# Kernel optimization log

Hardware: AMD Instinct MI355X
Metric: run time of the kernel (lower is better)

## Reference

```python
import math
import jax, jax.numpy as jnp
from jax import lax
import numpy as np


D_MODEL = 1024
BATCH = 8
SEQ = 4096
DEPTH = 2
DEC_BATCH = 16
DEC_SEQ = 4096

GRID_W = 64
QBLK = 128
N_MEM = 256
EPS = 1e-6
ROPE_THETA = 10000.0
A_HEADS = 8
A_KV_HEADS = 2
A_GROUP = A_HEADS // A_KV_HEADS
A_DIM = 64
B_HEADS = 4
B_DIM = 64
B_VDIM = 2 * B_DIM
A_Q = A_HEADS * A_DIM
A_KV = A_KV_HEADS * A_DIM
B_QK = B_HEADS * 2 * B_DIM
B_V = B_HEADS * B_VDIM
EVEN_IN = A_Q + 2 * A_KV + 2 * B_QK + B_V
EVEN_MIX = A_HEADS * A_DIM + B_HEADS * B_VDIM
C_HEADS = 16
C_Q_RANK = 384
C_KV_RANK = 256
C_NOPE = 64
C_ROPE = 32
C_VDIM = 64
ODD_IN = C_Q_RANK + C_KV_RANK + C_ROPE
C_MIX = C_HEADS * C_VDIM
X_HEADS = 4
X_DIM = D_MODEL // X_HEADS
D_FF = ((-(-8 * D_MODEL // 3) + 255) // 256) * 256
N_EVEN = (DEPTH + 1) // 2
N_ODD = DEPTH // 2


def rms_norm(x, g):
    xf = x.astype(jnp.float32)
    y = xf * lax.rsqrt(jnp.mean(xf * xf, axis=-1, keepdims=True) + EPS)
    return (y * g.astype(jnp.float32)).astype(x.dtype)


def rope(x, ang):
    extra = x.ndim - 3
    c = jnp.cos(ang).reshape(ang.shape[0], *([1] * extra), -1).astype(x.dtype)
    s = jnp.sin(ang).reshape(ang.shape[0], *([1] * extra), -1).astype(x.dtype)
    x2 = x.reshape(*x.shape[:-1], -1, 2)
    x0, x1 = x2[..., 0], x2[..., 1]
    return jnp.stack([x0 * c - x1 * s, x0 * s + x1 * c], axis=-1).reshape(x.shape)


def rope_freqs(n_pairs):
    return ROPE_THETA ** (-jnp.arange(n_pairs, dtype=jnp.float32) / n_pairs)


def axial_angles(S):
    rows = S // GRID_W
    r = jnp.repeat(jnp.arange(rows, dtype=jnp.float32), GRID_W)
    c = jnp.tile(jnp.arange(GRID_W, dtype=jnp.float32), rows)
    f = rope_freqs(A_DIM // 4)
    return jnp.concatenate([r[:, None] * f, c[:, None] * f], axis=-1)


def linear_angles(S, dim):
    t = jnp.arange(S, dtype=jnp.float32)
    return t[:, None] * rope_freqs(dim // 2)


def alibi_slopes(n):
    return jnp.asarray(2.0 ** (-8.0 * np.arange(1, n + 1) / n), dtype=jnp.float32)


def query_block_sweep(fn, qs, S):
    nb = S // QBLK
    xs = tuple(jnp.swapaxes(q.reshape(q.shape[0], nb, QBLK, *q.shape[2:]), 0, 1) for q in qs)
    starts = jnp.arange(nb, dtype=jnp.int32) * QBLK
    out = lax.map(lambda a: fn(*a[0], a[1]), (xs, starts))
    return jnp.swapaxes(out, 0, 1).reshape(qs[0].shape[0], S, *out.shape[3:])


def gqa_axial(qa, ka, va, gq, gk, ang):
    B, S = qa.shape[:2]
    q = rope(rms_norm(qa.reshape(B, S, A_KV_HEADS, A_GROUP, A_DIM), gq), ang)
    k = rope(rms_norm(ka.reshape(B, S, A_KV_HEADS, A_DIM), gk), ang)
    v = va.reshape(B, S, A_KV_HEADS, A_DIM)
    scale = A_DIM ** -0.5

    def blk(qb, start):
        s = jnp.einsum('bqhgd,bkhd->bhgqk', qb, k).astype(jnp.float32) * scale
        p = jax.nn.softmax(s, axis=-1).astype(v.dtype)
        return jnp.einsum('bhgqk,bkhd->bqhgd', p, v)

    o = query_block_sweep(blk, (q,), S)
    return o.reshape(B, S, A_HEADS * A_DIM)


def diff_attn(qb_in, kb_in, vb_in, lq1, lk1, lq2, lk2, g_sub, lam_init):
    B, S = qb_in.shape[:2]
    q = qb_in.reshape(B, S, B_HEADS, 2, B_DIM)
    k = kb_in.reshape(B, S, B_HEADS, 2, B_DIM)
    v = vb_in.reshape(B, S, B_HEADS, B_VDIM)
    f32 = jnp.float32
    lam = (jnp.exp(jnp.sum(lq1.astype(f32) * lk1.astype(f32)))
           - jnp.exp(jnp.sum(lq2.astype(f32) * lk2.astype(f32))) + lam_init)
    slopes = alibi_slopes(B_HEADS)
    kpos = jnp.arange(S, dtype=f32)
    scale = B_DIM ** -0.5

    def blk(qblk, start):
        s = jnp.einsum('bqhcd,bkhcd->bhcqk', qblk, k).astype(f32) * scale
        qpos = start.astype(f32) + jnp.arange(QBLK, dtype=f32)
        bias = -slopes[:, None, None] * jnp.abs(qpos[:, None] - kpos[None, :])
        p = jax.nn.softmax(s + bias[None, :, None], axis=-1)
        a = (p[:, :, 0] - lam * p[:, :, 1]).astype(v.dtype)
        return jnp.einsum('bhqk,bkhe->bqhe', a, v)

    o = query_block_sweep(blk, (q,), S)
    o = rms_norm(o, g_sub) * (1.0 - lam_init)
    return o.reshape(B, S, B_V)


def mla(h, w_in, g_q, g_kv, w_uq, w_ukv, ang):
    B, S = h.shape[:2]
    a = h @ w_in
    cq, ckv, kr = jnp.split(a, [C_Q_RANK, C_Q_RANK + C_KV_RANK], axis=-1)
    q = (rms_norm(cq, g_q) @ w_uq).reshape(B, S, C_HEADS, C_NOPE + C_ROPE)
    qn, qr = q[..., :C_NOPE], rope(q[..., C_NOPE:], ang)
    kv = (rms_norm(ckv, g_kv) @ w_ukv).reshape(B, S, C_HEADS, C_NOPE + C_VDIM)
    kn, v = kv[..., :C_NOPE], kv[..., C_NOPE:]
    kr = rope(kr, ang)
    scale = (C_NOPE + C_ROPE) ** -0.5

    def blk(qnb, qrb, start):
        s = (jnp.einsum('bqhd,bkhd->bhqk', qnb, kn)
             + jnp.einsum('bqhd,bkd->bhqk', qrb, kr)).astype(jnp.float32) * scale
        p = jax.nn.softmax(s, axis=-1).astype(v.dtype)
        return jnp.einsum('bhqk,bkhd->bqhd', p, v)

    o = query_block_sweep(blk, (qn, qr), S)
    return o.reshape(B, S, C_MIX)


def memory_cross_attn(h, mem_n, w_q, w_kv, w_o):
    B, S = h.shape[:2]
    M = mem_n.shape[1]
    q = (h @ w_q).reshape(B, S, X_HEADS, X_DIM)
    kv = (mem_n @ w_kv).reshape(B, M, 2, X_HEADS, X_DIM)
    s = jnp.einsum('bqhd,bkhd->bhqk', q, kv[:, :, 0]).astype(jnp.float32) * (X_DIM ** -0.5)
    p = jax.nn.softmax(s, axis=-1).astype(h.dtype)
    o = jnp.einsum('bhqk,bkhd->bqhd', p, kv[:, :, 1]).reshape(B, S, X_HEADS * X_DIM)
    return o @ w_o


def swiglu(h, w_gu, w_down):
    g, u = jnp.split(h @ w_gu, 2, axis=-1)
    return (jax.nn.silu(g) * u) @ w_down


def trunk(x, mem, norm_mix, e_w_in, e_q_norm, e_k_norm, e_lam_q1, e_lam_k1, e_lam_q2,
          e_lam_k2, e_subln, e_w_out, o_w_in, o_q_norm, o_kv_norm, o_w_uq, o_w_ukv,
          o_w_out, norm_cross, norm_mem, w_cq, w_ckv, w_co, norm_ffn, w_gu, w_down,
          final_norm):
    S = x.shape[1]
    ang_axial = axial_angles(S)
    ang_lin = linear_angles(S, C_ROPE)
    splits = [A_Q, A_Q + A_KV, A_Q + 2 * A_KV, A_Q + 2 * A_KV + B_QK, A_Q + 2 * A_KV + 2 * B_QK]
    for layer in range(DEPTH):
        h = rms_norm(x, norm_mix[layer])
        if layer % 2 == 0:
            e = layer // 2
            qa, ka, va, qb, kb, vb = jnp.split(h @ e_w_in[e], splits, axis=-1)
            oa = gqa_axial(qa, ka, va, e_q_norm[e], e_k_norm[e], ang_axial)
            lam_init = 0.8 - 0.6 * math.exp(-0.3 * layer)
            ob = diff_attn(qb, kb, vb, e_lam_q1[e], e_lam_k1[e], e_lam_q2[e], e_lam_k2[e],
                           e_subln[e], lam_init)
            x = x + jnp.concatenate([oa, ob], axis=-1) @ e_w_out[e]
        else:
            o = layer // 2
            x = x + mla(h, o_w_in[o], o_q_norm[o], o_kv_norm[o], o_w_uq[o], o_w_ukv[o],
                        ang_lin) @ o_w_out[o]
        x = x + memory_cross_attn(rms_norm(x, norm_cross[layer]), rms_norm(mem, norm_mem[layer]),
                                  w_cq[layer], w_ckv[layer], w_co[layer])
        x = x + swiglu(rms_norm(x, norm_ffn[layer]), w_gu[layer], w_down[layer])
    return rms_norm(x, final_norm)


def setup_inputs(seed: int = 0) -> dict:
    key = jax.random.key(seed)
    ks = jax.random.split(key, 32)
    f32 = jnp.float32

    def w(k, shape, fan_in):
        return jax.random.normal(k, shape, f32) * (fan_in ** -0.5)

    def gain(k, shape):
        return 1.0 + 0.02 * jax.random.normal(k, shape, f32)

    def small(k, shape):
        return 0.1 * jax.random.normal(k, shape, f32)

    D = D_MODEL
    return {
        'x_prompt': jax.random.normal(ks[0], (BATCH, SEQ, D), f32),
        'x_sample': jax.random.normal(ks[1], (DEC_BATCH, DEC_SEQ, D), f32),
        'mem_prompt': jax.random.normal(ks[2], (BATCH, N_MEM, D), f32),
        'mem_sample': jax.random.normal(ks[3], (DEC_BATCH, N_MEM, D), f32),
        'norm_mix': gain(ks[4], (DEPTH, D)),
        'e_w_in': w(ks[5], (N_EVEN, D, EVEN_IN), D),
        'e_q_norm': gain(ks[6], (N_EVEN, A_DIM)),
        'e_k_norm': gain(ks[7], (N_EVEN, A_DIM)),
        'e_lam_q1': small(ks[8], (N_EVEN, B_DIM)),
        'e_lam_k1': small(ks[9], (N_EVEN, B_DIM)),
        'e_lam_q2': small(ks[10], (N_EVEN, B_DIM)),
        'e_lam_k2': small(ks[11], (N_EVEN, B_DIM)),
        'e_subln': gain(ks[12], (N_EVEN, B_VDIM)),
        'e_w_out': w(ks[13], (N_EVEN, EVEN_MIX, D), EVEN_MIX),
        'o_w_in': w(ks[14], (N_ODD, D, ODD_IN), D),
        'o_q_norm': gain(ks[15], (N_ODD, C_Q_RANK)),
        'o_kv_norm': gain(ks[16], (N_ODD, C_KV_RANK)),
        'o_w_uq': w(ks[17], (N_ODD, C_Q_RANK, C_HEADS * (C_NOPE + C_ROPE)), C_Q_RANK),
        'o_w_ukv': w(ks[18], (N_ODD, C_KV_RANK, C_HEADS * (C_NOPE + C_VDIM)), C_KV_RANK),
        'o_w_out': w(ks[19], (N_ODD, C_MIX, D), C_MIX),
        'norm_cross': gain(ks[20], (DEPTH, D)),
        'norm_mem': gain(ks[21], (DEPTH, D)),
        'w_cq': w(ks[22], (DEPTH, D, X_HEADS * X_DIM), D),
        'w_ckv': w(ks[23], (DEPTH, D, 2 * X_HEADS * X_DIM), D),
        'w_co': w(ks[24], (DEPTH, X_HEADS * X_DIM, D), X_HEADS * X_DIM),
        'norm_ffn': gain(ks[25], (DEPTH, D)),
        'w_gu': w(ks[26], (DEPTH, D, 2 * D_FF), D),
        'w_down': w(ks[27], (DEPTH, D_FF, D), D_FF),
        'final_norm': gain(ks[28], (D,)),
    }


def reference(x_prompt, x_sample, mem_prompt, mem_sample, norm_mix, e_w_in, e_q_norm,
              e_k_norm, e_lam_q1, e_lam_k1, e_lam_q2, e_lam_k2, e_subln, e_w_out, o_w_in,
              o_q_norm, o_kv_norm, o_w_uq, o_w_ukv, o_w_out, norm_cross, norm_mem, w_cq,
              w_ckv, w_co, norm_ffn, w_gu, w_down, final_norm):
    y_prompt = trunk(x_prompt, mem_prompt, norm_mix, e_w_in, e_q_norm, e_k_norm, e_lam_q1,
                     e_lam_k1, e_lam_q2, e_lam_k2, e_subln, e_w_out, o_w_in, o_q_norm,
                     o_kv_norm, o_w_uq, o_w_ukv, o_w_out, norm_cross, norm_mem, w_cq, w_ckv,
                     w_co, norm_ffn, w_gu, w_down, final_norm)
    y_sample = trunk(x_sample, mem_sample, norm_mix, e_w_in, e_q_norm, e_k_norm, e_lam_q1,
                     e_lam_k1, e_lam_q2, e_lam_k2, e_subln, e_w_out, o_w_in, o_q_norm,
                     o_kv_norm, o_w_uq, o_w_ukv, o_w_out, norm_cross, norm_mem, w_cq, w_ckv,
                     w_co, norm_ffn, w_gu, w_down, final_norm)
    return (y_prompt, y_sample)
```

## Files before the change

### kernel.hip

```cpp
#include <hip/hip_runtime.h>
#include <hip/hip_cooperative_groups.h>
#include <cstdio>
#include <cstdint>
namespace cg = cooperative_groups;
#ifndef PROBE_GEMM
#define PROBE_GEMM 1
#endif
#ifndef PROBE_NORM
#define PROBE_NORM 1
#endif
#ifndef PROBE_CROSS
#define PROBE_CROSS 1
#endif
#ifndef PROBE_ATTN
#define PROBE_ATTN 1
#endif

typedef unsigned short bf16_t;
typedef short bf16x8 __attribute__((ext_vector_type(8)));
typedef float f32x16 __attribute__((ext_vector_type(16)));
typedef float f32x2 __attribute__((ext_vector_type(2)));
typedef unsigned u32x4 __attribute__((ext_vector_type(4)));
typedef float f32x4 __attribute__((ext_vector_type(4)));
typedef short s16x4 __attribute__((ext_vector_type(4)));
#define LDS_AS __attribute__((address_space(3)))
typedef __bf16 bf16x2_t __attribute__((ext_vector_type(2)));
#define DI __device__ __forceinline__
#define MFMA(a, b, c) __builtin_amdgcn_mfma_f32_32x32x16_bf16((a), (b), (c), 0, 0, 0)

constexpr int D = 1024, SEQ = 4096, NBATCH = 24, NB = 8  , NCHUNK = NBATCH / NB, TC = NB * SEQ;
constexpr int NMEM = 256, DFF = 2816, EVEN_IN = 2304, ODD_IN = 672, ODD_PAD = 768;
constexpr float EPS = 1e-6f, LOG2E = 1.4426950408889634f;
constexpr int THREADS = 512, NWAVE = THREADS / 64;
constexpr size_t LDS_BYTES = 131072;

constexpr size_t al(size_t x) { return (x + 255) & ~(size_t)255; }
constexpr size_t B_BAR = 0;
constexpr size_t W_EIN = 16384;
constexpr size_t W_EOUT = W_EIN + al((size_t)EVEN_IN * D * 2);
constexpr size_t W_OIN = W_EOUT + al((size_t)D * D * 2);
constexpr size_t W_UQ = W_OIN + al((size_t)ODD_PAD * D * 2);
constexpr size_t W_UKV = W_UQ + al((size_t)1536 * 384 * 2);
constexpr size_t W_OOUT = W_UKV + al((size_t)2048 * 256 * 2);
constexpr size_t W_CQ = W_OOUT + al((size_t)D * D * 2);
constexpr size_t W_CKV = W_CQ + 2 * al((size_t)D * D * 2);
constexpr size_t W_CO = W_CKV + 2 * al((size_t)2048 * D * 2);
constexpr size_t W_GU = W_CO + 2 * al((size_t)D * D * 2);
constexpr size_t W_DOWN = W_GU + 2 * al((size_t)2 * DFF * D * 2);
constexpr size_t T_AX = W_DOWN + 2 * al((size_t)D * DFF * 2);
constexpr size_t T_LIN = T_AX + al((size_t)SEQ * 32 * 8);
constexpr size_t B_MEMN = T_LIN + al((size_t)SEQ * 16 * 8);
constexpr size_t B_KX = B_MEMN + 2 * al((size_t)NBATCH * NMEM * D * 2);
constexpr size_t B_H = B_KX + 2 * al((size_t)NBATCH * NMEM * 2048 * 2);
constexpr size_t B_MIX = B_H + al((size_t)TC * D * 2);
constexpr size_t B_BIG = B_MIX + al((size_t)TC * D * 2);
constexpr size_t E_QKV = B_BIG;
constexpr size_t E_PARK = E_QKV + al((size_t)TC * EVEN_IN * 2);
constexpr size_t E_END = E_PARK + (size_t)256 * THREADS * 64 * 4;
constexpr size_t O_A = B_BIG;
constexpr size_t O_Q = O_A + al((size_t)TC * ODD_PAD * 2);
constexpr size_t O_KV = O_Q + al((size_t)TC * 1536 * 2);
constexpr size_t O_END = O_KV + al((size_t)TC * 2048 * 2);
constexpr size_t X_Q = B_BIG;
constexpr size_t F_ACT = B_BIG;

struct Params {
    const float* in[29];
    float* out;
    char* ws;
};

// ... 165 lines not shown
        unsigned* ptr = (unsigned*)(qkv + (size_t)tok * EVEN_IN + 512 + kvh * 64 + 2 * p);
        const unsigned u = *ptr;
        const float x0 = bflo(u), x1 = bfhi(u);
        float ss = x0 * x0 + x1 * x1;
#pragma unroll
        for (int o = 16; o >= 1; o >>= 1) ss += __shfl_xor(ss, o);
        const float rstd = rsqrtf(ss * (1.0f / 64) + EPS);
        const float y0 = x0 * rstd * gk[2 * p], y1 = x1 * rstd * gk[2 * p + 1];
        const float2 cs = ax[(tok & (SEQ - 1)) * 32 + p];
        *ptr = pack2(y0 * cs.x - y1 * cs.y, y0 * cs.y + y1 * cs.x);
    }
}
DI void prep_odd(bf16_t* __restrict__ a, const float* __restrict__ gq, const float* __restrict__ gkv, const float2* __restrict__ lin) {
    const int tid_ = otid(), lane = tid_ & 63, wv = blockIdx.x * NWAVE + (tid_ >> 6), nw = gridDim.x * NWAVE;
    for (int row = wv; row < TC; row += nw) {
        unsigned* base = (unsigned*)(a + (size_t)row * ODD_PAD);
        unsigned uq[3], uk[2]; float sq = 0.f, sk = 0.f;
#pragma unroll
        for (int i = 0; i < 3; ++i) { uq[i] = base[i * 64 + lane]; const float a0 = bflo(uq[i]), a1 = bfhi(uq[i]); sq += a0 * a0 + a1 * a1; }
#pragma unroll
        for (int i = 0; i < 2; ++i) { uk[i] = base[192 + i * 64 + lane]; const float a0 = bflo(uk[i]), a1 = bfhi(uk[i]); sk += a0 * a0 + a1 * a1; }
        sq = wave_sum(sq); sk = wave_sum(sk);
        const float rq = rsqrtf(sq * (1.0f / 384) + EPS), rk = rsqrtf(sk * (1.0f / 256) + EPS);
#pragma unroll
        for (int i = 0; i < 3; ++i) { const int c = (i * 64 + lane) * 2; base[i * 64 + lane] = pack2(bflo(uq[i]) * rq * gq[c], bfhi(uq[i]) * rq * gq[c + 1]); }
#pragma unroll
        for (int i = 0; i < 2; ++i) { const int c = (i * 64 + lane) * 2; base[192 + i * 64 + lane] = pack2(bflo(uk[i]) * rk * gkv[c], bfhi(uk[i]) * rk * gkv[c + 1]); }
        if (lane < 16) {
            const unsigned u = base[320 + lane];
            const float x0 = bflo(u), x1 = bfhi(u);
            const float2 cs = lin[(row & (SEQ - 1)) * 16 + lane];
            base[320 + lane] = pack2(x0 * cs.x - x1 * cs.y, x0 * cs.y + x1 * cs.x);
        }
    }
}

namespace pg8 {
constexpr int BM = 256, BK = 64, HALF = 128, HTB = HALF * BK * 2, NXCD = 8, WGM = 8;
DI int lds_byte(int r, int c) { const int st = (r >> 4) * 2 + (c >> 5), rr = r & 15, cc = c & 31, ob = rr * 64 + cc * 2; return st * 1024 + (ob ^ (((ob >> 9) & 1) << 5)); }
DI void stage_rc(int b, int& R, int& C) { const int st = b / 1024, sb = b % 1024, swz = sb ^ (((sb >> 9) & 1) << 5); R = (st >> 1) * 16 + swz / 64; C = (st & 1) * 32 + (swz % 64) / 2; }
DI int perm32(int rho) { const int n = rho >> 4, i = rho & 15; return 8 * (i >> 2) + 4 * n + (i & 3); }
struct Unit { int pm, pn; };
struct Gemm { const bf16_t* A; const bf16_t* Bt; int M, NT, K, lda; size_t hstepB, tstepB; };
struct StaticOrder {
    int nM, nN, nwg, G, c;
    DI void init(int M, int NT, int G_, int c_) { nM = M / BM; nN = NT; nwg = nM * nN; G = G_; c = c_; }
    DI bool next(int i, Unit& u) const {
        const long L = (long)i * G + c; if (L >= nwg) return false;
        int wgid = (int)L; { const int q = nwg / NXCD, r = nwg % NXCD, xcd = wgid % NXCD, off = wgid / NXCD; wgid = (xcd < r ? xcd * (q + 1) : r * (q + 1) + (xcd - r) * q) + off; }
        const int nig = WGM * nN, gid = wgid / nig, fm = gid * WGM, gsz = (nM - fm) < WGM ? (nM - fm) : WGM;
        u.pm = fm + ((wgid % nig) % gsz); u.pn = (wgid % nig) / gsz; return true;
    }
};
template <class Epi>
DI void gemm_phase(LDS_AS unsigned char* lds, const Gemm g, const Epi& E) {
    StaticOrder S; S.init(g.M, g.NT, gridDim.x, blockIdx.x);
    const int tid = otid(), wid = __builtin_amdgcn_readfirstlane(tid >> 6), lane = tid & 63, wr = wid >> 2, wc = wid & 3, fr = lane & 15, fq = lane >> 4;
    const int K = g.K, nt = K / BK;
    unsigned voffA[2], voffB[2];
#pragma unroll
    for (int i = 0; i < 2; ++i) { int R, C; stage_rc(tid * 16 + i * 8192, R, C); const int Rb = Epi::PERM ? ((R & ~31) + perm32(R & 31)) : R;
        voffA[i] = (unsigned)(R * g.lda + C) * 2u; voffB[i] = (unsigned)(Rb * K + C) * 2u; }
    const size_t kstep = (size_t)(BK * 2);
    const size_t hstepA = (size_t)HALF * g.lda * 2, tstepA = 2 * hstepA, hstepB = g.hstepB, tstepB = g.tstepB;
    const unsigned ldsw = (unsigned)wid * 1024u;
    const int aoff = lds_byte(wr * 64 + fr, fq * 8), boff = lds_byte(wc * 32 + fr, fq * 8);
// ... 110 lines not shown
                    const f32x4 v0 = acc[ai][bj][m][0], v1 = acc[ai][bj][m][1];
                    u32x4 w; w.x = pack2(v0[0], v0[1]); w.y = pack2(v0[2], v0[3]); w.z = pack2(v1[0], v1[1]); w.w = pack2(v1[2], v1[3]);
                    *(u32x4*)(rowp + bj * HALF) = w;
                }
            }
    }
};
struct EpiSwiglu {
    static constexpr bool PERM = true;
    bf16_t* act;
    DI void operator()(const f32x4 (&acc)[2][2][4][2], const Unit& u, int wr, int wc, int fr, int fq) const {
        const int row0 = u.pm * BM + wr * 64 + fr, col0 = u.pn * HALF + wc * 32 + 8 * fq;
#pragma unroll
        for (int ai = 0; ai < 2; ++ai)
#pragma unroll
            for (int m = 0; m < 4; ++m) {
                float v[8];
#pragma unroll
                for (int n = 0; n < 2; ++n)
#pragma unroll
                    for (int j = 0; j < 4; ++j) { const float gg = acc[ai][0][m][n][j], uu = acc[ai][1][m][n][j]; v[4 * n + j] = gg * uu * __builtin_amdgcn_rcpf(1.0f + __builtin_amdgcn_exp2f(-gg * LOG2E)); }
                u32x4 w; w.x = pack2(v[0], v[1]); w.y = pack2(v[2], v[3]); w.z = pack2(v[4], v[5]); w.w = pack2(v[6], v[7]);
                *(u32x4*)(act + (size_t)(row0 + ai * HALF + m * 16) * DFF + col0) = w;
            }
    }
};
}
DI pg8::Gemm mk_gemm(const bf16_t* A, int lda, const bf16_t* Bt, int M, int N, int K) { return pg8::Gemm{A, Bt, M, N / 256, K, lda, (size_t)128 * K * 2, (size_t)256 * K * 2}; }

template <int DQK, int DV, int KT, int QMODE, bool ALIBI, bool NOMAX>
DI void attn_core(const bf16_t* __restrict__ q, int ldq, const bf16_t* __restrict__ k, int ldk, const bf16_t* __restrict__ k2, int ldk2,
                  const bf16_t* __restrict__ v, int ldv, int nkeys, int qpos0, float qscale, float slope2,
                  const float* __restrict__ qg, const float2* __restrict__ tab, char* smem, f32x16 (&o)[DV / 32], float& lsum) {
    constexpr int KROW = DQK * 2 + 16, VROW = DV * 2 + 16, KBYTES = KT * KROW, VBYTES = KT * VROW;
    constexpr int KCPR = DQK / 8  , KTOT = KT * KCPR, NKC = (KTOT + THREADS - 1) / THREADS, VCPR = DV / 8, VTOT = KT * VCPR, NVC = (VTOT + THREADS - 1) / THREADS;
    constexpr int NST = KT / 32, NKS = DQK / 16, NDT = DV / 32;
    static_assert(2 * (KBYTES + VBYTES) <= (int)LDS_BYTES, "lds");
    const int tid = otid(), lane = tid & 63, w = tid >> 6, r = lane & 31, h = lane >> 5;
    const int qpos = qpos0 + 32 * w + r;
    bf16x8 qf[NKS];
    {
        const bf16_t* qrow = q + (size_t)(32 * w + r) * ldq + 8 * h;
        u32x4 raw[NKS];
#pragma unroll
        for (int s = 0; s < NKS; ++s) raw[s] = *(const u32x4*)(qrow + 16 * s);
        if (QMODE == 1) {
            float ss = 0.f;
#pragma unroll
            for (int s = 0; s < NKS; ++s) {
                const unsigned u[4] = {raw[s].x, raw[s].y, raw[s].z, raw[s].w};
#pragma unroll
                for (int j = 0; j < 4; ++j) { const float a0 = bflo(u[j]), a1 = bfhi(u[j]); ss += a0 * a0 + a1 * a1; }
            }
            ss += __shfl_xor(ss, 32);
            const float rstd = rsqrtf(ss * (1.0f / 64) + EPS) * qscale;
#pragma unroll
            for (int s = 0; s < NKS; ++s) {
                unsigned u[4] = {raw[s].x, raw[s].y, raw[s].z, raw[s].w};
#pragma unroll
                for (int j = 0; j < 4; ++j) {
                    const int d0 = 16 * s + 8 * h + 2 * j;
                    const float y0 = bflo(u[j]) * rstd * qg[d0], y1 = bfhi(u[j]) * rstd * qg[d0 + 1];
                    const float2 cs = tab[qpos * 32 + (d0 >> 1)];
                    u[j] = pack2(y0 * cs.x - y1 * cs.y, y0 * cs.y + y1 * cs.x);
                }
                raw[s] = u32x4{u[0], u[1], u[2], u[3]};
            }
// ... 31 lines not shown
    }
#define ATT_GLOADV(key0_)                                                                                             \
    {                                                                                                                 \
        _Pragma("unroll") for (int i = 0; i < NVC; ++i) {                                                             \
            const int cid = tid + THREADS * i, key = cid / VCPR, cc = cid - key * VCPR;                               \
            if (VTOT % THREADS == 0 || cid < VTOT) rv[i] = *(const u32x4*)(v + (size_t)((key0_) + key) * ldv + cc * 8); \
        }                                                                                                             \
    }
#define ATT_LSTOREK(buf_)                                                                                             \
    {                                                                                                                 \
        _Pragma("unroll") for (int i = 0; i < NKC; ++i) {                                                             \
            const int cid = tid + THREADS * i, key = cid / KCPR, cc = cid - key * KCPR;                               \
            if (KTOT % THREADS == 0 || cid < KTOT) *(u32x4*)(kbuf + (buf_) * KBYTES + key * KROW + cc * 16) = rk[i];  \
        }                                                                                                             \
    }
#define ATT_LSTOREV(buf_)                                                                                             \
    {                                                                                                                 \
        _Pragma("unroll") for (int i = 0; i < NVC; ++i) {                                                             \
            const int cid = tid + THREADS * i, key = cid / VCPR, cc = cid - key * VCPR;                               \
            if (VTOT % THREADS == 0 || cid < VTOT) *(u32x4*)(vbuf + (buf_) * VBYTES + key * VROW + cc * 16) = rv[i];  \
        }                                                                                                             \
    }
#define ATT_QK(buf_, X_)                                                                                              \
    {                                                                                                                 \
        const char* kb_ = kbuf + (buf_) * KBYTES + r * KROW + h * 16;                                                 \
        _Pragma("unroll") for (int st = 0; st < NST; ++st) {                                                          \
            X_[st] = MFMA(*(const bf16x8*)(kb_ + 32 * st * KROW), qf[0], zero16);                                     \
            _Pragma("unroll") for (int ks = 1; ks < NKS; ++ks) X_[st] = MFMA(*(const bf16x8*)(kb_ + 32 * st * KROW + ks * 32), qf[ks], X_[st]); \
        }                                                                                                             \
    }
#define ATT_SMPV(t_, vb_, X_)                                                                                         \
    {                                                                                                                 \
        if (NOMAX) {                                                                                                  \
            _Pragma("unroll") for (int st = 0; st < NST; ++st)                                                        \
                _Pragma("unroll") for (int i = 0; i < 16; ++i) X_[st][i] = __builtin_amdgcn_exp2f(X_[st][i]);         \
        } else {                                                                                                      \
            float mx = -1e30f;                                                                                        \
            const float dq = (float)(qpos - ((t_) * KT + 4 * h));                                                     \
            _Pragma("unroll") for (int st = 0; st < NST; ++st)                                                        \
                _Pragma("unroll") for (int i = 0; i < 16; ++i) {                                                      \
                    if (ALIBI) X_[st][i] = __builtin_fmaf(-slope2, fabsf(dq - (float)(32 * st + (i & 3) + 8 * (i >> 2))), X_[st][i]); \
                    mx = fmaxf(mx, X_[st][i]);                                                                        \
                }                                                                                                     \
            mx = fmaxf(mx, __shfl_xor(mx, 32));                                                                       \
            const float mn = fmaxf(m, mx);                                                                            \
            const float alpha = __builtin_amdgcn_exp2f(m - mn);                                                       \
            m = mn;                                                                                                   \
            _Pragma("unroll") for (int st = 0; st < NST; ++st)                                                        \
                _Pragma("unroll") for (int i = 0; i < 16; ++i) X_[st][i] = __builtin_amdgcn_exp2f(X_[st][i] - mn);    \
            if (__any(alpha != 1.0f)) {                                                                               \
                _Pragma("unroll") for (int dt = 0; dt < NDT; ++dt)                                                    \
                    _Pragma("unroll") for (int i = 0; i < 16; ++i) o[dt][i] *= alpha;                                 \
                _Pragma("unroll") for (int i = 0; i < 16; ++i) ol[i] *= alpha;                                        \
            }                                                                                                         \
        }                                                                                                             \
        const char* vbp_ = vbuf + (vb_) * VBYTES + vlane;                                                             \
        _Pragma("unroll") for (int st = 0; st < NST; ++st)                                                            \
            _Pragma("unroll") for (int s = 0; s < 2; ++s) {                                                           \
                u32x4 pk;                                                                                             \
                pk.x = pack2(X_[st][8 * s + 0], X_[st][8 * s + 1]); pk.y = pack2(X_[st][8 * s + 2], X_[st][8 * s + 3]); \
                pk.z = pack2(X_[st][8 * s + 4], X_[st][8 * s + 5]); pk.w = pack2(X_[st][8 * s + 6], X_[st][8 * s + 7]); \
                const bf16x8 pb = __builtin_bit_cast(bf16x8, pk);                                                     \
                ol = MFMA(ones8, pb, ol);                                                                             \
                _Pragma("unroll") for (int dt = 0; dt < NDT; ++dt) {                                                  \
                    const char* va = vbp_ + (32 * st + 16 * s) * VROW + 64 * dt;                                      \
                    const s16x4 lo = __builtin_amdgcn_ds_read_tr16_b64_v4i16((LDS_AS s16x4*)(va));                    \
                    const s16x4 hi = __builtin_amdgcn_ds_read_tr16_b64_v4i16((LDS_AS s16x4*)(va + 8 * VROW));        \
                    o[dt] = MFMA(__builtin_shufflevector(lo, hi, 0, 1, 2, 3, 4, 5, 6, 7), pb, o[dt]);                 \
// ... 30 lines not shown
    __syncthreads();
    for (int t = 0; t < ntiles; t += 2) {
        ATT_STEP(t, 0, xa, xb)
        ATT_STEP(t + 1, 1, xb, xa)
    }
    lsum = ol[0];
#undef ATT_GLOADK
#undef ATT_GLOADV
#undef ATT_LSTOREK
#undef ATT_LSTOREV
#undef ATT_QK
#undef ATT_SMPV
#undef ATT_STEP
}
template <int NDT>
DI void store_o(bf16_t* dst, int ld, f32x16 (&o)[NDT], float inv) {
    const int tid_ = otid(), lane = tid_ & 63, w = tid_ >> 6, r = lane & 31, h = lane >> 5;
    bf16_t* row = dst + (size_t)(32 * w + r) * ld + 4 * h;
#pragma unroll
    for (int dt = 0; dt < NDT; ++dt)
#pragma unroll
        for (int g = 0; g < 4; ++g) {
            uint2 vv; vv.x = pack2(o[dt][4 * g] * inv, o[dt][4 * g + 1] * inv); vv.y = pack2(o[dt][4 * g + 2] * inv, o[dt][4 * g + 3] * inv);
            *(uint2*)(row + 32 * dt + 8 * g) = vv;
        }
}
DI int swz_item(int base) {
    const int G = gridDim.x, i = blockIdx.x;
    if (G & 7) return base + i;
    return base + (i & 7) * (G >> 3) + (i >> 3);
}

constexpr int QT = SEQ / 256;
DI void attn_even(const bf16_t* qkv, float* park, bf16_t* mix, const Params& p, const float2* ax, float lam_init, char* smem) {
    float d1 = 0.f, d2 = 0.f;
    for (int i = 0; i < 64; ++i) { d1 += p.in[8][i] * p.in[9][i]; d2 += p.in[10][i] * p.in[11][i]; }
    const float lam = __expf(d1) - __expf(d2) + lam_init;
    const int tid_ = otid(), lane = tid_ & 63, h = lane >> 5;
    float4* mypark = (float4*)(park + ((size_t)blockIdx.x * THREADS + tid_) * 64);
    constexpr int NDIFF = NB * 4 * QT, NGQA = NB * 8 * QT;
    for (int base = 0; base < NDIFF + NGQA; base += gridDim.x) {
        const int it = swz_item(base);
        if (it >= NDIFF + NGQA) continue;
        if (it < NDIFF) {
            const int b = it / (4 * QT), hd = (it / QT) & 3, qt = it % QT;
            const size_t row0 = (size_t)b * SEQ + qt * 256;
            const float slope2 = exp2f(-2.0f * (hd + 1)) * LOG2E;
            const bf16_t* qp = qkv + row0 * EVEN_IN + 768 + hd * 128;
            const bf16_t* kp = qkv + (size_t)b * SEQ * EVEN_IN + 1280 + hd * 128;
            const bf16_t* vp = qkv + (size_t)b * SEQ * EVEN_IN + 1792 + hd * 128;
            f32x16 o0[4]; float l0;
            attn_core<64, 128, 64, 0, true, false>(qp, EVEN_IN, kp, EVEN_IN, nullptr, 0, vp, EVEN_IN, SEQ, qt * 256, 1.0f, slope2, nullptr, nullptr, smem, o0, l0);
            const float i0 = 1.0f / l0;
#pragma unroll
            for (int dt = 0; dt < 4; ++dt)
#pragma unroll
                for (int g = 0; g < 4; ++g) mypark[dt * 4 + g] = make_float4(o0[dt][4 * g] * i0, o0[dt][4 * g + 1] * i0, o0[dt][4 * g + 2] * i0, o0[dt][4 * g + 3] * i0);
            asm volatile("" ::: "memory");
            attn_core<64, 128, 64, 0, true, false>(qp + 64, EVEN_IN, kp + 64, EVEN_IN, nullptr, 0, vp, EVEN_IN, SEQ, qt * 256, 1.0f, slope2, nullptr, nullptr, smem, o0, l0);
            const float i1 = lam / l0;
            float ss = 0.f;
            asm volatile("" ::: "memory");
#pragma unroll
            for (int dt = 0; dt < 4; ++dt)
#pragma unroll
                for (int g = 0; g < 4; ++g) {
                    const float4 pv = mypark[dt * 4 + g];
                    const float pa[4] = {pv.x, pv.y, pv.z, pv.w};
#pragma unroll
                    for (int e = 0; e < 4; ++e) { const float vv = pa[e] - i1 * o0[dt][4 * g + e]; o0[dt][4 * g + e] = vv; ss += vv * vv; }
                }
            ss += __shfl_xor(ss, 32);
            const float rstd = rsqrtf(ss * (1.0f / 128) + EPS) * (1.0f - lam_init);
#pragma unroll
            for (int dt = 0; dt < 4; ++dt)
#pragma unroll
                for (int i = 0; i < 16; ++i) o0[dt][i] *= p.in[12][32 * dt + crow(i, h)];
            store_o<4>(mix + row0 * D + 512 + hd * 128, D, o0, rstd);
        } else {
            const int j = it - NDIFF;
            const int b = j / (8 * QT), hd = (j / QT) & 7, qt = j % QT, kvh = hd >> 2;
            const size_t row0 = (size_t)b * SEQ + qt * 256;
            f32x16 o[2]; float l;
            attn_core<64, 64, 64, 1, false, true>(qkv + row0 * EVEN_IN + hd * 64, EVEN_IN, qkv + (size_t)b * SEQ * EVEN_IN + 512 + kvh * 64, EVEN_IN, nullptr, 0,
                                            qkv + (size_t)b * SEQ * EVEN_IN + 640 + kvh * 64, EVEN_IN, SEQ, qt * 256, 0.125f * LOG2E, 0.f, p.in[6], ax, smem, o, l);
            store_o<2>(mix + row0 * D + hd * 64, D, o, 1.0f / l);
        }
    }
}
DI void attn_mla(const bf16_t* qb, const bf16_t* kv, const bf16_t* a, bf16_t* mix, const float2* lin, char* smem) {
    constexpr int NIT = NB * 16 * QT;
    for (int base = 0; base < NIT; base += gridDim.x) {
        const int it = swz_item(base);
        if (it >= NIT) continue;
        const int b = it / (16 * QT), hd = (it / QT) & 15, qt = it % QT;
        const size_t row0 = (size_t)b * SEQ + qt * 256;
        f32x16 o[2]; float l;
        attn_core<96, 64, 64, 2, false, false>(qb + row0 * 1536 + hd * 96, 1536, kv + (size_t)b * SEQ * 2048 + hd * 128, 2048, a + (size_t)b * SEQ * ODD_PAD + 640, ODD_PAD,
                                        kv + (size_t)b * SEQ * 2048 + hd * 128 + 64, 2048, SEQ, qt * 256, 1.0f, 0.f, nullptr, lin, smem, o, l);
        store_o<2>(mix + row0 * D + hd * 64, D, o, 1.0f / l);
    }
}
DI void attn_cross(const bf16_t* qx, const bf16_t* kvx, bf16_t* mix, int seq0, char* smem) {
    constexpr int NIT = NB * 4 * QT * 2;
    for (int base = 0; base < NIT; base += gridDim.x) {
        const int it = swz_item(base);
        if (it >= NIT) continue;
        const int b = it / (8 * QT), hd = (it / (2 * QT)) & 3, qt = (it >> 1) % QT, half = it & 1;
        const size_t row0 = (size_t)b * SEQ + qt * 256;
        const bf16_t* kvb = kvx + (size_t)(seq0 + b) * NMEM * 2048;
        f32x16 o[4]; float l;
        attn_core<256, 128, 32, 0, false, false>(qx + row0 * D + hd * 256, D, kvb + hd * 256, 2048, nullptr, 0, kvb + 1024 + hd * 256 + half * 128, 2048, NMEM, 0,
                                          1.0f, 0.f, nullptr, nullptr, smem, o, l);
        store_o<4>(mix + row0 * D + hd * 256 + half * 128, D, o, 1.0f / l);
    }
}

extern "C" __global__ void __launch_bounds__(THREADS, 2) fwd_mega(Params p) {
    extern __shared__ __attribute__((aligned(16))) char smem[];
    LDS_AS unsigned char* lds = (LDS_AS unsigned char*)smem;
    cg::grid_group grid = cg::this_grid();
    char* ws = p.ws;
    __shared__ uint4 xb_words;
    if (threadIdx.x == 0) xb_words = make_uint4(0u, 0u, 0u, 0u);
    __syncthreads();
    const XcdBarrier xb = xcd_barrier_post((unsigned*)(ws + B_BAR), (volatile LDS_AS unsigned*)&xb_words);
    bf16_t* wEin = (bf16_t*)(ws + W_EIN); bf16_t* wEout = (bf16_t*)(ws + W_EOUT); bf16_t* wOin = (bf16_t*)(ws + W_OIN);
    bf16_t* wUq = (bf16_t*)(ws + W_UQ); bf16_t* wUkv = (bf16_t*)(ws + W_UKV); bf16_t* wOout = (bf16_t*)(ws + W_OOUT);
    float2* ax = (float2*)(ws + T_AX); float2* lin = (float2*)(ws + T_LIN);
    bf16_t* H = (bf16_t*)(ws + B_H); bf16_t* MIX = (bf16_t*)(ws + B_MIX);

    convert_weight(p.in[5], wEin, D, EVEN_IN, EVEN_IN, smem, 768, 1280, 0.125f * LOG2E);
    convert_weight(p.in[13], wEout, D, D, D, smem);
    convert_weight(p.in[14], wOin, D, ODD_IN, ODD_PAD, smem);
    convert_weight(p.in[17], wUq, 384, 1536, 1536, smem, 0, 1536, 0.10206207261596575f * LOG2E);
    convert_weight(p.in[18], wUkv, 256, 2048, 2048, smem);
    convert_weight(p.in[19], wOout, D, D, D, smem);
    for (int l = 0; l < 2; ++l) {
        convert_weight(p.in[22] + (size_t)l * D * D, (bf16_t*)(ws + W_CQ) + (size_t)l * D * D, D, D, D, smem, 0, D, 0.0625f * LOG2E);
        convert_weight(p.in[23] + (size_t)l * D * 2048, (bf16_t*)(ws + W_CKV) + (size_t)l * 2048 * D, D, 2048, 2048, smem);
        convert_weight(p.in[24] + (size_t)l * D * D, (bf16_t*)(ws + W_CO) + (size_t)l * D * D, D, D, D, smem);
        convert_weight(p.in[26] + (size_t)l * D * 2 * DFF, (bf16_t*)(ws + W_GU) + (size_t)l * 2 * DFF * D, D, 2 * DFF, 2 * DFF, smem);
        convert_weight(p.in[27] + (size_t)l * DFF * D, (bf16_t*)(ws + W_DOWN) + (size_t)l * D * DFF, DFF, D, D, smem);
        rmsnorm_rows(p.in[2], p.in[21] + l * D, (bf16_t*)(ws + B_MEMN) + (size_t)l * NBATCH * NMEM * D, 8 * NMEM);
        rmsnorm_rows(p.in[3], p.in[21] + l * D, (bf16_t*)(ws + B_MEMN) + (size_t)l * NBATCH * NMEM * D + (size_t)8 * NMEM * D, 16 * NMEM);
    }
    build_tables(ax, lin);
    xcd_barrier(xb);
    for (int l = 0; l < 2; ++l) {
        pg8::EpiBf16 e{(bf16_t*)(ws + B_KX) + (size_t)l * NBATCH * NMEM * 2048, 2048};
        pg8::gemm_phase(lds, mk_gemm((const bf16_t*)(ws + B_MEMN) + (size_t)l * NBATCH * NMEM * D, D, (const bf16_t*)(ws + W_CKV) + (size_t)l * 2048 * D, NBATCH * NMEM, 2048, D), e);
    }
    xcd_barrier(xb);

    for (int ch = 0; ch < NCHUNK; ++ch) {
        const float* xin = (ch == 0) ? p.in[0] : p.in[1] + (size_t)(ch - 1) * TC * D;
        float* xo = p.out + (size_t)ch * TC * D;
        for (int layer = 0; layer < 2; ++layer) {
            const float* xcur = (layer == 0) ? xin : xo;
            for (int rep_ = 0; rep_ < PROBE_NORM; ++rep_) rmsnorm_rows(xcur, p.in[4] + layer * D, H, TC);
            xcd_barrier(xb);
            const bf16_t* wout;
            if (layer == 0) {
                bf16_t* qkv = (bf16_t*)(ws + E_QKV);
                for (int rep_ = 0; rep_ < PROBE_GEMM; ++rep_) { pg8::EpiBf16 e{qkv, EVEN_IN}; pg8::gemm_phase(lds, mk_gemm(H, D, wEin, TC, EVEN_IN, D), e); }
                xcd_barrier(xb);
                kprep_even(qkv, p.in[7], ax);
                xcd_barrier(xb);
                for (int rep_ = 0; rep_ < PROBE_ATTN; ++rep_) attn_even(qkv, (float*)(ws + E_PARK), MIX, p, ax, 0.2f, smem);
                wout = wEout;
            } else {
                bf16_t* a = (bf16_t*)(ws + O_A); bf16_t* qb = (bf16_t*)(ws + O_Q); bf16_t* kv = (bf16_t*)(ws + O_KV);
                for (int rep_ = 0; rep_ < PROBE_GEMM; ++rep_) { pg8::EpiBf16 e{a, ODD_PAD}; pg8::gemm_phase(lds, mk_gemm(H, D, wOin, TC, ODD_PAD, D), e); }
                xcd_barrier(xb);
                prep_odd(a, p.in[15], p.in[16], lin);
                xcd_barrier(xb);
                for (int rep_ = 0; rep_ < PROBE_GEMM; ++rep_) { pg8::EpiBf16 e{qb, 1536}; pg8::gemm_phase(lds, mk_gemm(a, ODD_PAD, wUq, TC, 1536, 384), e); }
                for (int rep_ = 0; rep_ < PROBE_GEMM; ++rep_) { pg8::EpiBf16 e{kv, 2048}; pg8::gemm_phase(lds, mk_gemm(a + 384, ODD_PAD, wUkv, TC, 2048, 256), e); }
                xcd_barrier(xb);
                for (int rep_ = 0; rep_ < PROBE_ATTN; ++rep_) attn_mla(qb, kv, a, MIX, lin, smem);
                wout = wOout;
            }
            xcd_barrier(xb);
            { pg8::EpiResid e{xcur, xo}; pg8::gemm_phase(lds, mk_gemm(MIX, D, wout, TC, D, D), e); }
            xcd_barrier(xb);
            for (int rep_ = 0; rep_ < PROBE_NORM; ++rep_) rmsnorm_rows(xo, p.in[20] + layer * D, H, TC);
            xcd_barrier(xb);
            for (int rep_ = 0; rep_ < PROBE_GEMM; ++rep_) { pg8::EpiBf16 e{(bf16_t*)(ws + X_Q), D}; pg8::gemm_phase(lds, mk_gemm(H, D, (const bf16_t*)(ws + W_CQ) + (size_t)layer * D * D, TC, D, D), e); }
            xcd_barrier(xb);
            for (int rep_ = 0; rep_ < PROBE_CROSS; ++rep_) attn_cross((const bf16_t*)(ws + X_Q), (const bf16_t*)(ws + B_KX) + (size_t)layer * NBATCH * NMEM * 2048, MIX, ch * NB, smem);
            xcd_barrier(xb);
            { pg8::EpiResid e{xo, xo}; pg8::gemm_phase(lds, mk_gemm(MIX, D, (const bf16_t*)(ws + W_CO) + (size_t)layer * D * D, TC, D, D), e); }
            xcd_barrier(xb);
            for (int rep_ = 0; rep_ < PROBE_NORM; ++rep_) rmsnorm_rows(xo, p.in[25] + layer * D, H, TC);
            xcd_barrier(xb);
            for (int rep_ = 0; rep_ < PROBE_GEMM; ++rep_) { pg8::EpiSwiglu e{(bf16_t*)(ws + F_ACT)};
              pg8::Gemm g{H, (const bf16_t*)(ws + W_GU) + (size_t)layer * 2 * DFF * D, TC, DFF / 128, D, D, (size_t)DFF * D * 2, (size_t)128 * D * 2};
              pg8::gemm_phase(lds, g, e); }
            xcd_barrier(xb);
            { pg8::EpiResid e{xo, xo}; pg8::gemm_phase(lds, mk_gemm((const bf16_t*)(ws + F_ACT), DFF, (const bf16_t*)(ws + W_DOWN) + (size_t)layer * D * DFF, TC, D, DFF), e); }
            xcd_barrier(xb);
        }
        rmsnorm_final(xo, p.in[28], TC);
    }
}

extern "C" void kernel_launch(void* const* d_in, const int* in_sizes, int n_in, void* d_out, int out_size, void* d_ws, size_t ws_size, hipStream_t stream) {
    static int grid_blocks = 0;
    if (!grid_blocks) {
        int dev = 0, cus = 0, per_cu = 0;
        (void)hipGetDevice(&dev);
        (void)hipDeviceGetAttribute(&cus, hipDeviceAttributeMultiprocessorCount, dev);
        (void)hipFuncSetAttribute((const void*)fwd_mega, hipFuncAttributeMaxDynamicSharedMemorySize, (int)LDS_BYTES);
// ... 18 lines not shown
```

Baseline: 13.54 ms.

## Skip online softmax max tracking when Cauchy-Schwarz norm bound guarantees safe exp

Adds passes that compute per-(batch, head) maximum squared norms of Q and K, reduced with atomicMax into a workspace. Attention then selects a NOMAX variant with no running-max rescaling whenever the product of norms bounds the logits below a safe threshold. ALiBi bias is folded into the NOMAX path so the differential heads can use it too. It also widens V LDS row padding. This costs an extra read pass over Q and K plus a barrier in exchange for cheaper softmax inner loops. The fast path depends on the input magnitudes.

Result: faster. 12.81 ms (-5.4%).

```diff
diff --git a/kernel.hip b/kernel.hip
--- a/kernel.hip
+++ b/kernel.hip
@@ -36,7 +36,8 @@
 
 constexpr size_t al(size_t x) { return (x + 255) & ~(size_t)255; }
 constexpr size_t B_BAR = 0;
-constexpr size_t W_EIN = 16384;
+constexpr size_t B_NORMS = 16384;
+constexpr size_t W_EIN = 32768;
 constexpr size_t W_EOUT = W_EIN + al((size_t)EVEN_IN * D * 2);
 constexpr size_t W_OIN = W_EOUT + al((size_t)D * D * 2);
 constexpr size_t W_UQ = W_OIN + al((size_t)ODD_PAD * D * 2);
@@ -268,6 +269,77 @@
             const float2 cs = lin[(row & (SEQ - 1)) * 16 + lane];
             base[320 + lane] = pack2(x0 * cs.x - x1 * cs.y, x0 * cs.y + x1 * cs.x);
         }
+    }
+}
+
+
+DI void normmax_even(const bf16_t* __restrict__ qkv, unsigned* __restrict__ nd, char* smem) {
+    const int tid = otid(), lane = tid & 63, w = tid >> 6;
+    float* red = (float*)smem;
+    for (int item = blockIdx.x; item < NB * 32; item += gridDim.x) {
+        const int b = item & 7, slab = item >> 3;
+        float mq = 0.f, mk = 0.f;
+        for (int i = 0; i < 16; ++i) {
+            const bf16_t* row = qkv + ((size_t)b * SEQ + slab * 128 + w * 16 + i) * EVEN_IN;
+            const u32x4 uq = *(const u32x4*)(row + 768 + 8 * lane), uk = *(const u32x4*)(row + 1280 + 8 * lane);
+            float sq = 0.f, sk = 0.f;
+#pragma unroll
+            for (int j = 0; j < 4; ++j) { const float a0 = bflo(uq[j]), a1 = bfhi(uq[j]), b0 = bflo(uk[j]), b1 = bfhi(uk[j]); sq += a0 * a0 + a1 * a1; sk += b0 * b0 + b1 * b1; }
+#pragma unroll
+            for (int o = 1; o <= 4; o <<= 1) { sq += __shfl_xor(sq, o); sk += __shfl_xor(sk, o); }
+            mq = fmaxf(mq, sq); mk = fmaxf(mk, sk);
+        }
+        if ((lane & 7) == 0) { red[(w * 8 + (lane >> 3)) * 2] = mq; red[(w * 8 + (lane >> 3)) * 2 + 1] = mk; }
+        __syncthreads();
+        if (tid < 16) {
+            float m = 0.f;
+#pragma unroll
+            for (int ww = 0; ww < NWAVE; ++ww) m = fmaxf(m, red[ww * 16 + tid]);
+            atomicMax(nd + b * 16 + tid, __float_as_uint(m));
+        }
+        __syncthreads();
+    }
+}
+DI void normmax_mla(const bf16_t* __restrict__ qb, const bf16_t* __restrict__ kv, const bf16_t* __restrict__ a, unsigned* __restrict__ nmx, char* smem) {
+    const int tid = otid(), lane = tid & 63, w = tid >> 6;
+    float* red = (float*)smem;
+    for (int item = blockIdx.x; item < NB * 32; item += gridDim.x) {
+        const int b = item & 7, slab = item >> 3;
+        float mq = 0.f, mk = 0.f;
+        for (int i = 0; i < 16; ++i) {
+            const size_t r = (size_t)b * SEQ + slab * 128 + w * 16 + i;
+            float sq = 0.f, sk = 0.f, sr = 0.f;
+#pragma unroll
+            for (int c = 0; c < 3; ++c) {
+                const u32x4 u = *(const u32x4*)(qb + r * 1536 + 24 * lane + 8 * c);
+#pragma unroll
+                for (int j = 0; j < 4; ++j) { const float a0 = bflo(u[j]), a1 = bfhi(u[j]); sq += a0 * a0 + a1 * a1; }
+            }
+#pragma unroll
+            for (int c = 0; c < 4; ++c) {
+                const u32x4 u = *(const u32x4*)(kv + r * 2048 + 32 * lane + 8 * c);
+#pragma unroll
+                for (int j = 0; j < 4; ++j) { const float a0 = bflo(u[j]), a1 = bfhi(u[j]); sk += a0 * a0 + a1 * a1; }
+            }
+#pragma unroll
+            for (int c = 0; c < 4; ++c) {
+                const u32x4 u = *(const u32x4*)(a + r * ODD_PAD + 640 + 8 * c);
+#pragma unroll
+                for (int j = 0; j < 4; ++j) { const float a0 = bflo(u[j]), a1 = bfhi(u[j]); sr += a0 * a0 + a1 * a1; }
+            }
+            sq += __shfl_xor(sq, 1); sq += __shfl_xor(sq, 2);
+            sk += __shfl_xor(sk, 1);
+            mq = fmaxf(mq, sq); mk = fmaxf(mk, sk + sr);
+        }
+        if ((lane & 3) == 0) { red[(w * 16 + (lane >> 2)) * 2] = mq; red[(w * 16 + (lane >> 2)) * 2 + 1] = mk; }
+        __syncthreads();
+        if (tid < 32) {
+            float m = 0.f;
+#pragma unroll
+            for (int ww = 0; ww < NWAVE; ++ww) m = fmaxf(m, red[ww * 32 + tid]);
+            atomicMax(nmx + b * 32 + tid, __float_as_uint(m));
+        }
+        __syncthreads();
     }
 }
 
@@ -444,7 +516,7 @@
 DI void attn_core(const bf16_t* __restrict__ q, int ldq, const bf16_t* __restrict__ k, int ldk, const bf16_t* __restrict__ k2, int ldk2,
                   const bf16_t* __restrict__ v, int ldv, int nkeys, int qpos0, float qscale, float slope2,
                   const float* __restrict__ qg, const float2* __restrict__ tab, char* smem, f32x16 (&o)[DV / 32], float& lsum) {
-    constexpr int KROW = DQK * 2 + 16, VROW = DV * 2 + 16, KBYTES = KT * KROW, VBYTES = KT * VROW;
+    constexpr int KROW = DQK * 2 + 16, VROW = DV * 2 + 64  , KBYTES = KT * KROW, VBYTES = KT * VROW;
     constexpr int KCPR = DQK / 8  , KTOT = KT * KCPR, NKC = (KTOT + THREADS - 1) / THREADS, VCPR = DV / 8, VTOT = KT * VCPR, NVC = (VTOT + THREADS - 1) / THREADS;
     constexpr int NST = KT / 32, NKS = DQK / 16, NDT = DV / 32;
     static_assert(2 * (KBYTES + VBYTES) <= (int)LDS_BYTES, "lds");
@@ -542,8 +614,13 @@
 #define ATT_SMPV(t_, vb_, X_)                                                                                         \
     {                                                                                                                 \
         if (NOMAX) {                                                                                                  \
+            const float dqn = (float)(qpos - ((t_) * KT + 4 * h));                                                    \
             _Pragma("unroll") for (int st = 0; st < NST; ++st)                                                        \
-                _Pragma("unroll") for (int i = 0; i < 16; ++i) X_[st][i] = __builtin_amdgcn_exp2f(X_[st][i]);         \
+                _Pragma("unroll") for (int i = 0; i < 16; ++i) {                                                      \
+                    float xv_ = X_[st][i];                                                                            \
+                    if (ALIBI) xv_ = __builtin_fmaf(-slope2, fabsf(dqn - (float)(32 * st + (i & 3) + 8 * (i >> 2))), xv_); \
+                    X_[st][i] = __builtin_amdgcn_exp2f(xv_);                                                          \
+                }                                                                                                     \
         } else {                                                                                                      \
             float mx = -1e30f;                                                                                        \
             const float dq = (float)(qpos - ((t_) * KT + 4 * h));                                                     \
@@ -640,10 +717,12 @@
 }
 
 constexpr int QT = SEQ / 256;
-DI void attn_even(const bf16_t* qkv, float* park, bf16_t* mix, const Params& p, const float2* ax, float lam_init, char* smem) {
-    float d1 = 0.f, d2 = 0.f;
-    for (int i = 0; i < 64; ++i) { d1 += p.in[8][i] * p.in[9][i]; d2 += p.in[10][i] * p.in[11][i]; }
+constexpr float NOMAX_BOUND = 90.f;
+DI void attn_even(const bf16_t* qkv, float* park, bf16_t* mix, const Params& p, const float2* ax, const unsigned* nd, float lam_init, char* smem) {
+    float d1 = 0.f, d2 = 0.f, gq = 0.f, gk = 0.f;
+    for (int i = 0; i < 64; ++i) { d1 += p.in[8][i] * p.in[9][i]; d2 += p.in[10][i] * p.in[11][i]; gq = fmaxf(gq, fabsf(p.in[6][i])); gk = fmaxf(gk, fabsf(p.in[7][i])); }
     const float lam = __expf(d1) - __expf(d2) + lam_init;
+    const float bound_gqa = 64.f * 0.125f * LOG2E * gq * gk * 1.03f;
     const int tid_ = otid(), lane = tid_ & 63, h = lane >> 5;
     float4* mypark = (float4*)(park + ((size_t)blockIdx.x * THREADS + tid_) * 64);
     constexpr int NDIFF = NB * 4 * QT, NGQA = NB * 8 * QT;
@@ -657,15 +736,22 @@
             const bf16_t* qp = qkv + row0 * EVEN_IN + 768 + hd * 128;
             const bf16_t* kp = qkv + (size_t)b * SEQ * EVEN_IN + 1280 + hd * 128;
             const bf16_t* vp = qkv + (size_t)b * SEQ * EVEN_IN + 1792 + hd * 128;
-            f32x16 o0[4]; float l0;
-            attn_core<64, 128, 64, 0, true, false>(qp, EVEN_IN, kp, EVEN_IN, nullptr, 0, vp, EVEN_IN, SEQ, qt * 256, 1.0f, slope2, nullptr, nullptr, smem, o0, l0);
-            const float i0 = 1.0f / l0;
-#pragma unroll
-            for (int dt = 0; dt < 4; ++dt)
-#pragma unroll
-                for (int g = 0; g < 4; ++g) mypark[dt * 4 + g] = make_float4(o0[dt][4 * g] * i0, o0[dt][4 * g + 1] * i0, o0[dt][4 * g + 2] * i0, o0[dt][4 * g + 3] * i0);
-            asm volatile("" ::: "memory");
-            attn_core<64, 128, 64, 0, true, false>(qp + 64, EVEN_IN, kp + 64, EVEN_IN, nullptr, 0, vp, EVEN_IN, SEQ, qt * 256, 1.0f, slope2, nullptr, nullptr, smem, o0, l0);
+            f32x16 o0[4]; float l0 = 1.f;
+#pragma unroll 1
+            for (int c = 0; c < 2; ++c) {
+                const unsigned* nn = nd + (b * 8 + hd * 2 + c) * 2;
+                const float bound = sqrtf(__uint_as_float(nn[0]) * __uint_as_float(nn[1])) * 1.03f;
+                if (bound < NOMAX_BOUND) attn_core<64, 128, 64, 0, true, true>(qp + 64 * c, EVEN_IN, kp + 64 * c, EVEN_IN, nullptr, 0, vp, EVEN_IN, SEQ, qt * 256, 1.0f, slope2, nullptr, nullptr, smem, o0, l0);
+                else attn_core<64, 128, 64, 0, true, false>(qp + 64 * c, EVEN_IN, kp + 64 * c, EVEN_IN, nullptr, 0, vp, EVEN_IN, SEQ, qt * 256, 1.0f, slope2, nullptr, nullptr, smem, o0, l0);
+                if (c == 0) {
+                    const float i0 = 1.0f / l0;
+#pragma unroll
+                    for (int dt = 0; dt < 4; ++dt)
+#pragma unroll
+                        for (int g = 0; g < 4; ++g) mypark[dt * 4 + g] = make_float4(o0[dt][4 * g] * i0, o0[dt][4 * g + 1] * i0, o0[dt][4 * g + 2] * i0, o0[dt][4 * g + 3] * i0);
+                    asm volatile("" ::: "memory");
+                }
+            }
             const float i1 = lam / l0;
             float ss = 0.f;
             asm volatile("" ::: "memory");
@@ -689,23 +775,29 @@
             const int j = it - NDIFF;
             const int b = j / (8 * QT), hd = (j / QT) & 7, qt = j % QT, kvh = hd >> 2;
             const size_t row0 = (size_t)b * SEQ + qt * 256;
+            const bf16_t* qp = qkv + row0 * EVEN_IN + hd * 64;
+            const bf16_t* kp = qkv + (size_t)b * SEQ * EVEN_IN + 512 + kvh * 64;
+            const bf16_t* vp = qkv + (size_t)b * SEQ * EVEN_IN + 640 + kvh * 64;
             f32x16 o[2]; float l;
-            attn_core<64, 64, 64, 1, false, true>(qkv + row0 * EVEN_IN + hd * 64, EVEN_IN, qkv + (size_t)b * SEQ * EVEN_IN + 512 + kvh * 64, EVEN_IN, nullptr, 0,
-                                            qkv + (size_t)b * SEQ * EVEN_IN + 640 + kvh * 64, EVEN_IN, SEQ, qt * 256, 0.125f * LOG2E, 0.f, p.in[6], ax, smem, o, l);
+            if (bound_gqa < NOMAX_BOUND) attn_core<64, 64, 64, 1, false, true>(qp, EVEN_IN, kp, EVEN_IN, nullptr, 0, vp, EVEN_IN, SEQ, qt * 256, 0.125f * LOG2E, 0.f, p.in[6], ax, smem, o, l);
+            else attn_core<64, 64, 64, 1, false, false>(qp, EVEN_IN, kp, EVEN_IN, nullptr, 0, vp, EVEN_IN, SEQ, qt * 256, 0.125f * LOG2E, 0.f, p.in[6], ax, smem, o, l);
             store_o<2>(mix + row0 * D + hd * 64, D, o, 1.0f / l);
         }
     }
 }
-DI void attn_mla(const bf16_t* qb, const bf16_t* kv, const bf16_t* a, bf16_t* mix, const float2* lin, char* smem) {
+DI void attn_mla(const bf16_t* qb, const bf16_t* kv, const bf16_t* a, bf16_t* mix, const float2* lin, const unsigned* nmx, char* smem) {
     constexpr int NIT = NB * 16 * QT;
     for (int base = 0; base < NIT; base += gridDim.x) {
         const int it = swz_item(base);
         if (it >= NIT) continue;
         const int b = it / (16 * QT), hd = (it / QT) & 15, qt = it % QT;
         const size_t row0 = (size_t)b * SEQ + qt * 256;
+        const unsigned* nn = nmx + (b * 16 + hd) * 2;
+        const float bound = sqrtf(__uint_as_float(nn[0]) * __uint_as_float(nn[1])) * 1.03f;
+        const bf16_t* kb_ = kv + (size_t)b * SEQ * 2048 + hd * 128;
         f32x16 o[2]; float l;
-        attn_core<96, 64, 64, 2, false, false>(qb + row0 * 1536 + hd * 96, 1536, kv + (size_t)b * SEQ * 2048 + hd * 128, 2048, a + (size_t)b * SEQ * ODD_PAD + 640, ODD_PAD,
-                                        kv + (size_t)b * SEQ * 2048 + hd * 128 + 64, 2048, SEQ, qt * 256, 1.0f, 0.f, nullptr, lin, smem, o, l);
+        if (bound < NOMAX_BOUND) attn_core<96, 64, 64, 2, false, true>(qb + row0 * 1536 + hd * 96, 1536, kb_, 2048, a + (size_t)b * SEQ * ODD_PAD + 640, ODD_PAD, kb_ + 64, 2048, SEQ, qt * 256, 1.0f, 0.f, nullptr, lin, smem, o, l);
+        else attn_core<96, 64, 64, 2, false, false>(qb + row0 * 1536 + hd * 96, 1536, kb_, 2048, a + (size_t)b * SEQ * ODD_PAD + 640, ODD_PAD, kb_ + 64, 2048, SEQ, qt * 256, 1.0f, 0.f, nullptr, lin, smem, o, l);
         store_o<2>(mix + row0 * D + hd * 64, D, o, 1.0f / l);
     }
 }
@@ -754,6 +846,7 @@
         rmsnorm_rows(p.in[3], p.in[21] + l * D, (bf16_t*)(ws + B_MEMN) + (size_t)l * NBATCH * NMEM * D + (size_t)8 * NMEM * D, 16 * NMEM);
     }
     build_tables(ax, lin);
+    if (blockIdx.x == 0) for (int i = threadIdx.x; i < 4096; i += THREADS) ((unsigned*)(ws + B_NORMS))[i] = 0u;
     xcd_barrier(xb);
     for (int l = 0; l < 2; ++l) {
         pg8::EpiBf16 e{(bf16_t*)(ws + B_KX) + (size_t)l * NBATCH * NMEM * 2048, 2048};
@@ -774,8 +867,9 @@
                 for (int rep_ = 0; rep_ < PROBE_GEMM; ++rep_) { pg8::EpiBf16 e{qkv, EVEN_IN}; pg8::gemm_phase(lds, mk_gemm(H, D, wEin, TC, EVEN_IN, D), e); }
                 xcd_barrier(xb);
                 kprep_even(qkv, p.in[7], ax);
+                normmax_even(qkv, (unsigned*)(ws + B_NORMS) + ch * 128, smem);
                 xcd_barrier(xb);
-                for (int rep_ = 0; rep_ < PROBE_ATTN; ++rep_) attn_even(qkv, (float*)(ws + E_PARK), MIX, p, ax, 0.2f, smem);
+                for (int rep_ = 0; rep_ < PROBE_ATTN; ++rep_) attn_even(qkv, (float*)(ws + E_PARK), MIX, p, ax, (const unsigned*)(ws + B_NORMS) + ch * 128, 0.2f, smem);
                 wout = wEout;
             } else {
                 bf16_t* a = (bf16_t*)(ws + O_A); bf16_t* qb = (bf16_t*)(ws + O_Q); bf16_t* kv = (bf16_t*)(ws + O_KV);
@@ -786,7 +880,9 @@
                 for (int rep_ = 0; rep_ < PROBE_GEMM; ++rep_) { pg8::EpiBf16 e{qb, 1536}; pg8::gemm_phase(lds, mk_gemm(a, ODD_PAD, wUq, TC, 1536, 384), e); }
                 for (int rep_ = 0; rep_ < PROBE_GEMM; ++rep_) { pg8::EpiBf16 e{kv, 2048}; pg8::gemm_phase(lds, mk_gemm(a + 384, ODD_PAD, wUkv, TC, 2048, 256), e); }
                 xcd_barrier(xb);
-                for (int rep_ = 0; rep_ < PROBE_ATTN; ++rep_) attn_mla(qb, kv, a, MIX, lin, smem);
+                normmax_mla(qb, kv, a, (unsigned*)(ws + B_NORMS) + 384 + ch * 256, smem);
+                xcd_barrier(xb);
+                for (int rep_ = 0; rep_ < PROBE_ATTN; ++rep_) attn_mla(qb, kv, a, MIX, lin, (const unsigned*)(ws + B_NORMS) + 384 + ch * 256, smem);
                 wout = wOout;
             }
             xcd_barrier(xb);
```
